# Performance work log

Measured on AMD Instinct MI355X. Metric: run time of the kernel, lower is better.

## Reference

```python
import jax, jax.numpy as jnp
from jax import lax
import numpy as np

D_MODEL = 1024
BATCH = 1
SEQ = 16384
DEPTH = 2
DEC_BATCH = 128
DEC_SEQ = 4
PAST_LEN = 16384

A_DK = 64
A_DV = 64
A_WIDTH = D_MODEL // 4
A_HEADS = A_WIDTH // A_DK
HGRN_CHUNK = 64
B_WIDTH = D_MODEL // 4
B_GROUPS = 4
CONV_WIDTH = 31
C_HEAD_DIM = 64
C_WIDTH = D_MODEL // 2
C_HEADS = C_WIDTH // C_HEAD_DIM
C_KV_HEADS = C_HEADS // 4
C_GROUP = C_HEADS // C_KV_HEADS
WINDOW = 128
ROPE_THETA = 10000.0
MIX_WIDTH = A_WIDTH + B_WIDTH + C_WIDTH
IN_COLS = 4 * A_WIDTH + 2 * B_WIDTH + C_WIDTH + 2 * C_KV_HEADS * C_HEAD_DIM
D_FF = -(-(8 * D_MODEL) // (3 * 256)) * 256
PLE_DIM = 256
EPS = 1e-6


def _rmsnorm(x, g):
    xf = x.astype(jnp.float32)
    y = xf * lax.rsqrt(jnp.mean(xf * xf, axis=-1, keepdims=True) + EPS)
    return (y * g.astype(jnp.float32)).astype(x.dtype)


def _rope(x, pos):
    half = x.shape[-1] // 2
    inv = ROPE_THETA ** (-jnp.arange(half, dtype=jnp.float32) / half)
    ang = pos[:, None] * inv[None, :]
    cos = jnp.cos(ang)[:, None, :]
    sin = jnp.sin(ang)[:, None, :]
    xf = x.astype(jnp.float32)
    x1, x2 = xf[..., :half], xf[..., half:]
    return jnp.concatenate([x1 * cos - x2 * sin, x2 * cos + x1 * sin], axis=-1).astype(x.dtype)


def _hgrn_chunk(S, xs):
    q, k, v, g = xs
    C = q.shape[1]
    G = jnp.cumsum(g, axis=1)
    causal = jnp.tril(jnp.ones((C, C), dtype=bool))[None, :, :, None, None]
    decay = jnp.exp(jnp.where(causal, G[:, :, None] - G[:, None, :], -jnp.inf))
    att = jnp.einsum('bthk,btshk,bshk->bhts', q, decay, k)
    o = jnp.einsum('bhts,bshv->bthv', att, v) + jnp.einsum('bthk,bhkv->bthv', q * jnp.exp(G), S)
    G_end = G[:, -1]
    S = jnp.exp(G_end)[..., None] * S + jnp.einsum('bshk,bshv->bhkv', k * jnp.exp(G_end[:, None] - G), v)
    return S, o


def _hgrn(S0, q, k, v, g):
    B, T, H, _ = q.shape
    C = min(HGRN_CHUNK, T)
    n = T // C

    def chunks(a):
        return a.reshape(B, n, C, H, a.shape[-1]).swapaxes(0, 1)

    S, o = lax.scan(_hgrn_chunk, S0, (chunks(q), chunks(k), chunks(v), chunks(g)))
    return S, o.swapaxes(0, 1).reshape(B, T, H, -1)


def _conv_module(u, buf, w, b, ln_g, ln_b):
    B, T, Cw = u.shape
    xpad = jnp.concatenate([buf.astype(u.dtype), u], axis=1)
    y = lax.conv_general_dilated(xpad, w[:, None, :].astype(u.dtype), (1,), 'VALID',
                                 dimension_numbers=('NWC', 'WIO', 'NWC'), feature_group_count=Cw)
    y = y.astype(jnp.float32) + b.astype(jnp.float32)
    yg = y.reshape(B, T, B_GROUPS, Cw // B_GROUPS)
    mu = jnp.mean(yg, axis=-1, keepdims=True)
    var = jnp.mean(jnp.square(yg - mu), axis=-1, keepdims=True)
    y = ((yg - mu) * lax.rsqrt(var + EPS)).reshape(B, T, Cw) * ln_g.astype(jnp.float32) + ln_b.astype(jnp.float32)
    return jax.nn.silu(y).astype(u.dtype), xpad[:, -(CONV_WIDTH - 1):]


def _sink_attention(q, k, v, mask, sinks):
    s = jnp.einsum('...qhgd,...khd->...hgqk', q, k).astype(jnp.float32) * (C_HEAD_DIM ** -0.5)
    s = jnp.where(mask[..., None, None, :, :], s, -jnp.inf)
    sink = sinks.astype(jnp.float32).reshape(C_KV_HEADS, C_GROUP)[:, :, None, None]
    m = jnp.maximum(jnp.max(s, axis=-1, keepdims=True), sink)
    p = jnp.exp(s - m)
    p = p / (jnp.sum(p, axis=-1, keepdims=True) + jnp.exp(sink - m))
    return jnp.einsum('...hgqk,...khd->...qhgd', p.astype(v.dtype), v)


def _swa_prompt(q, k, v, sinks):
    B, T = q.shape[:2]
    nb = T // WINDOW
    qb = q.reshape(B, nb, WINDOW, C_KV_HEADS, C_GROUP, C_HEAD_DIM)

    def band(a):
        ab = a.reshape(B, nb, WINDOW, C_KV_HEADS, C_HEAD_DIM)
        prev = jnp.pad(ab[:, :-1], ((0, 0), (1, 0), (0, 0), (0, 0), (0, 0)))
        return jnp.concatenate([prev, ab], axis=2)

    i = jnp.arange(WINDOW)[:, None]
    j = jnp.arange(2 * WINDOW)[None, :]
    rel = WINDOW + i - j
    key_pos = jnp.arange(nb)[:, None, None] * WINDOW - WINDOW + j[None]
    mask = (rel >= 0) & (rel <= WINDOW) & (key_pos >= 0)
    o = _sink_attention(qb, band(k), band(v), mask, sinks)
    return o.reshape(B, T, C_WIDTH)


def _swa_sample(q, k, v, kbuf, vbuf, start, sinks):
    B, T = q.shape[:2]
    w_buf = kbuf.shape[1]
    k_all = jnp.concatenate([kbuf.astype(k.dtype), k], axis=1)
    v_all = jnp.concatenate([vbuf.astype(v.dtype), v], axis=1)
    q_pos = start + jnp.arange(T)
    k_pos = start - w_buf + jnp.arange(w_buf + T)
    rel = q_pos[:, None] - k_pos[None, :]
    mask = (rel >= 0) & (rel <= WINDOW)
    o = _sink_attention(q.reshape(B, T, C_KV_HEADS, C_GROUP, C_HEAD_DIM), k_all, v_all, mask, sinks)
    return o.reshape(B, T, C_WIDTH), k_all[:, -w_buf:], v_all[:, -w_buf:]


def _layer(x, p, start, s_hgrn, conv_buf, kbuf, vbuf, lb, wl):
    (w_in, a_onorm, conv_w, conv_b, conv_ln_g, conv_ln_b, q_norm, k_norm, sinks, w_out,
     norm_mix, norm_ffn, w_gate, w_up, w_down, ple_norm, w_ple_gate, w_ple_proj) = wl
    B, T, _ = x.shape
    f32 = jnp.float32
    z = _rmsnorm(x, norm_mix) @ w_in
    kv_w = C_KV_HEADS * C_HEAD_DIM
    sizes = [A_WIDTH] * 4 + [B_WIDTH] * 2 + [C_WIDTH, kv_w, kv_w]
    aq, af, ai, ag, bu, bg, cq, ck, cv = jnp.split(z, np.cumsum(sizes)[:-1].tolist(), axis=-1)

    def heads(a, d):
        return a.reshape(B, T, -1, d)

    zf = af.astype(f32)
    logf = jnp.logaddexp(jnp.log(lb), jnp.log1p(-lb) + jax.nn.log_sigmoid(zf))
    kin = (1.0 - lb) * jax.nn.sigmoid(-zf)
    if s_hgrn is None:
        s_hgrn = jnp.zeros((B, A_HEADS, A_DK, A_DV), f32)
    s_new, oa = _hgrn(s_hgrn.astype(f32), heads(aq.astype(f32), A_DK), heads(kin, A_DK),
                      heads(ai.astype(f32), A_DV), heads(logf, A_DK))
    oa = _rmsnorm(oa, a_onorm) * jax.nn.silu(heads(ag.astype(f32), A_DV))
    oa = oa.reshape(B, T, A_WIDTH).astype(x.dtype)

    u = bu * jax.nn.sigmoid(bg)
    if conv_buf is None:
        conv_buf = jnp.zeros((B, CONV_WIDTH - 1, B_WIDTH), u.dtype)
    ob, conv_new = _conv_module(u, conv_buf, conv_w, conv_b, conv_ln_g, conv_ln_b)

    pos = start + jnp.arange(T, dtype=f32)
    q = _rope(_rmsnorm(heads(cq, C_HEAD_DIM), q_norm), pos)
    k = _rope(_rmsnorm(heads(ck, C_HEAD_DIM), k_norm), pos)
    v = heads(cv, C_HEAD_DIM)
    if kbuf is None:
        oc = _swa_prompt(q, k, v, sinks)
        k_new, v_new = k[:, -WINDOW:], v[:, -WINDOW:]
    else:
        oc, k_new, v_new = _swa_sample(q, k, v, kbuf, vbuf, start, sinks)

    h = x + jnp.concatenate([oa, ob, oc], axis=-1) @ w_out
    hn = _rmsnorm(h, norm_ffn)
    h = h + (jax.nn.silu(hn @ w_gate) * (hn @ w_up)) @ w_down
    gate = jax.nn.sigmoid(_rmsnorm(h, ple_norm) @ w_ple_gate)
    h = h + gate * (p.astype(h.dtype) @ w_ple_proj)
    return h, s_new, conv_new, k_new, v_new


def setup_inputs(seed: int = 0) -> dict:
    key = jax.random.key(seed)
    ks = jax.random.split(key, 32)
    f32 = jnp.float32
    w_buf = min(WINDOW, PAST_LEN)

    def nrm(k, shape, s):
        return s * jax.random.normal(k, shape, f32)

    return {
        'x_prompt': nrm(ks[0], (BATCH, SEQ, D_MODEL), 1.0),
        'x_sample': nrm(ks[1], (DEC_BATCH, DEC_SEQ, D_MODEL), 1.0),
        'state_hgrn': nrm(ks[2], (DEPTH, DEC_BATCH, A_HEADS, A_DK, A_DV), 0.5),
        'state_conv': nrm(ks[3], (DEPTH, DEC_BATCH, CONV_WIDTH - 1, B_WIDTH), 0.5),
        'cache_swa_k': nrm(ks[4], (DEPTH, DEC_BATCH, w_buf, C_KV_HEADS, C_HEAD_DIM), 1.0),
        'cache_swa_v': nrm(ks[5], (DEPTH, DEC_BATCH, w_buf, C_KV_HEADS, C_HEAD_DIM), 1.0),
        'p_prompt': nrm(ks[6], (DEPTH, BATCH, SEQ, PLE_DIM), 1.0),
        'p_sample': nrm(ks[7], (DEPTH, DEC_BATCH, DEC_SEQ, PLE_DIM), 1.0),
        'a_lower': nrm(ks[8], (DEPTH, A_WIDTH), 1.0),
        'w_in': nrm(ks[9], (DEPTH, D_MODEL, IN_COLS), D_MODEL ** -0.5),
        'a_onorm': 1.0 + nrm(ks[10], (DEPTH, A_DV), 0.05),
        'conv_w': nrm(ks[11], (DEPTH, CONV_WIDTH, B_WIDTH), CONV_WIDTH ** -0.5),
        'conv_b': nrm(ks[12], (DEPTH, B_WIDTH), 0.01),
        'conv_ln_g': 1.0 + nrm(ks[13], (DEPTH, B_WIDTH), 0.05),
        'conv_ln_b': nrm(ks[14], (DEPTH, B_WIDTH), 0.01),
        'q_norm': 1.0 + nrm(ks[15], (DEPTH, C_HEAD_DIM), 0.05),
        'k_norm': 1.0 + nrm(ks[16], (DEPTH, C_HEAD_DIM), 0.05),
        'sinks': nrm(ks[17], (DEPTH, C_HEADS), 0.5),
        'w_out': nrm(ks[18], (DEPTH, MIX_WIDTH, D_MODEL), MIX_WIDTH ** -0.5),
        'norm_mix': 1.0 + nrm(ks[19], (DEPTH, D_MODEL), 0.05),
        'norm_ffn': 1.0 + nrm(ks[20], (DEPTH, D_MODEL), 0.05),
        'w_gate': nrm(ks[21], (DEPTH, D_MODEL, D_FF), D_MODEL ** -0.5),
        'w_up': nrm(ks[22], (DEPTH, D_MODEL, D_FF), D_MODEL ** -0.5),
        'w_down': nrm(ks[23], (DEPTH, D_FF, D_MODEL), D_FF ** -0.5),
        'ple_norm': 1.0 + nrm(ks[24], (DEPTH, D_MODEL), 0.05),
        'w_ple_gate': nrm(ks[25], (DEPTH, D_MODEL, D_MODEL), D_MODEL ** -0.5),
        'w_ple_proj': nrm(ks[26], (DEPTH, PLE_DIM, D_MODEL), PLE_DIM ** -0.5),
    }


def reference(x_prompt, x_sample, state_hgrn, state_conv, cache_swa_k, cache_swa_v, p_prompt, p_sample,
              a_lower, w_in, a_onorm, conv_w, conv_b, conv_ln_g, conv_ln_b, q_norm, k_norm, sinks, w_out,
              norm_mix, norm_ffn, w_gate, w_up, w_down, ple_norm, w_ple_gate, w_ple_proj):
    lbs = jnp.cumsum(jax.nn.softmax(a_lower.astype(jnp.float32), axis=0), axis=0)
    lbs = lbs - lbs[0:1]
    hp, hs = x_prompt, x_sample
    sp_h, sp_c, sp_k, sp_v = [], [], [], []
    ss_h, ss_c, ss_k, ss_v = [], [], [], []
    for l in range(DEPTH):
        wl = (w_in[l], a_onorm[l], conv_w[l], conv_b[l], conv_ln_g[l], conv_ln_b[l], q_norm[l], k_norm[l],
              sinks[l], w_out[l], norm_mix[l], norm_ffn[l], w_gate[l], w_up[l], w_down[l], ple_norm[l],
              w_ple_gate[l], w_ple_proj[l])
        hp, a1, a2, a3, a4 = _layer(hp, p_prompt[l], 0, None, None, None, None, lbs[l], wl)
        hs, b1, b2, b3, b4 = _layer(hs, p_sample[l], PAST_LEN, state_hgrn[l], state_conv[l],
                                    cache_swa_k[l], cache_swa_v[l], lbs[l], wl)
        sp_h.append(a1); sp_c.append(a2); sp_k.append(a3); sp_v.append(a4)
        ss_h.append(b1); ss_c.append(b2); ss_k.append(b3); ss_v.append(b4)
    return (hp, hs,
            jnp.stack(sp_h), jnp.stack(sp_c), jnp.stack(sp_k), jnp.stack(sp_v),
            jnp.stack(ss_h), jnp.stack(ss_c), jnp.stack(ss_k), jnp.stack(ss_v))
```

## Files before the change

### kernel.hip

```cpp
#include <hip/hip_runtime.h>
#include <hip/hip_cooperative_groups.h>
#include <cstdio>
#include <cstdint>
namespace cg = cooperative_groups;
namespace pg8 {
#define PG8_LAS __attribute__((address_space(3)))
typedef unsigned short bf16_t;
typedef short bf16x8 __attribute__((ext_vector_type(8)));
typedef float f32x4 __attribute__((ext_vector_type(4)));
typedef unsigned u32x4 __attribute__((ext_vector_type(4)));
constexpr int BM = 256, BK = 64, HALF = 128, HTB = HALF * BK * 2  , STAGE_BYTES = 8 * HTB, NXCD = 8, WGM = 8;

__host__ __device__ __forceinline__ int lds_byte(int r, int c) { const int st = (r >> 4) * 2 + (c >> 5), rr = r & 15, cc = c & 31, ob = rr * 64 + cc * 2; return st * 1024 + (ob ^ (((ob >> 9) & 1) << 5)); }
__host__ __device__ __forceinline__ void stage_rc(int b, int& R, int& C) { const int st = b / 1024, sb = b % 1024, swz = sb ^ (((sb >> 9) & 1) << 5); R = (st >> 1) * 16 + swz / 64; C = (st & 1) * 32 + (swz % 64) / 2; }
__host__ __device__ __forceinline__ int perm32(int rho) { const int n = rho >> 4, i = rho & 15; return 8 * (i >> 2) + 4 * n + (i & 3); }

struct Unit { int pm, pn; };
struct Gemm { const bf16_t* A; const bf16_t* Bt; int M, N, K; };

struct StaticOrder {
    int nM, nN, nwg, G, c;
    __host__ __device__ void init(int M, int N, int G_, int c_) { nM = M / BM; nN = N / BM; nwg = nM * nN; G = G_; c = c_; }
    __host__ __device__ bool next(int i, Unit& u) const {
        const long L = (long)i * G + c; if (L >= nwg) return false;
// ... 176 lines not shown
#define XB_TOPGEN   3392
#define XCD_BAR_WORDS 3456
#define XB_SPIN_CAP (1u << 18)

__device__ __forceinline__ unsigned xb_ld(unsigned* p)              { return __hip_atomic_load(p, __ATOMIC_RELAXED, __HIP_MEMORY_SCOPE_AGENT); }
__device__ __forceinline__ unsigned xb_add(unsigned* p, unsigned v) { return __hip_atomic_fetch_add(p, v, __ATOMIC_RELAXED, __HIP_MEMORY_SCOPE_AGENT); }
__device__ __forceinline__ unsigned xb_xcc_id() { return (unsigned)__builtin_amdgcn_s_getreg((3 << 11) | 20) & 0xFu; }
#define XB_SPIN(cond, bar) do { unsigned _sp = 0; while (cond) { __builtin_amdgcn_s_sleep(1); \
    if ((++_sp & 255u) == 0u) { if (xb_ld(&(bar)[XB_TMO])) break; if (_sp > XB_SPIN_CAP) { atomicAdd(&(bar)[XB_TMO], 1u); break; } } } } while (0)

struct XcdBarrier {
    unsigned* bar; unsigned x; int wv;
    volatile LAS unsigned* st;
};

__device__ __forceinline__ XcdBarrier xcd_barrier_post(unsigned* bar, volatile LAS unsigned* st) {
    XcdBarrier b; b.bar = bar; b.x = xb_xcc_id(); b.st = st;
    if (threadIdx.x == 0) (void)xb_add(&bar[XB_XCNT(b.x)], 1u);
    return b;
}
__device__ __forceinline__ void xcd_barrier_complete(unsigned* bar, unsigned x, unsigned& nloc, unsigned& nx) {
    const unsigned G = gridDim.x * gridDim.y * gridDim.z;
    unsigned sum, cnt, mine, sp = 0u;
    for (;;) {
        sum = 0u; cnt = 0u; mine = 0u;
#pragma unroll
        for (unsigned j = 0; j < 16; ++j) { const unsigned c = xb_ld(&bar[XB_XCNT(j)]); sum += c; cnt += (c > 0u) ? 1u : 0u; mine = (j == x) ? c : mine; }
        if (sum == G) break;
        __builtin_amdgcn_s_sleep(1);
        if ((++sp & 255u) == 0u) { if (xb_ld(&bar[XB_TMO])) break; if (sp > XB_SPIN_CAP) { atomicAdd(&bar[XB_TMO], 1u); break; } }
    }
    nloc = mine > 0u ? mine : 1u; nx = cnt > 0u ? cnt : 1u;
}

__device__ __forceinline__ void xcd_barrier(const XcdBarrier& b) {
    asm volatile("s_waitcnt vmcnt(0)" ::: "memory");
    __syncthreads();
    unsigned xm_ = ~0u; asm volatile("" : "+s"(xm_));
    int xw_ = b.wv; asm volatile("" : "+s"(xw_));
    if (xw_ == 0 && __builtin_amdgcn_mbcnt_hi(xm_, __builtin_amdgcn_mbcnt_lo(xm_, 0u)) == 0u) {
        unsigned* bar = b.bar;
        __builtin_amdgcn_s_waitcnt(0);
        unsigned nloc = b.st[0], nx = b.st[1];
        if (nloc == 0u) { xcd_barrier_complete(bar, b.x, nloc, nx); b.st[0] = nloc; b.st[1] = nx; }
        const unsigned old = xb_add(&bar[XB_XSUB(b.x)], 1u);
        const unsigned gen = old / nloc;
        if (old + 1u == (gen + 1u) * nloc) {
            __builtin_amdgcn_fence(__ATOMIC_RELEASE, "agent");
            asm volatile("s_waitcnt vmcnt(0)" ::: "memory");
            const unsigned og = xb_add(&bar[XB_TOP], 1u);
            const unsigned tg = og / nx;
            if (og + 1u == (tg + 1u) * nx) xb_add(&bar[XB_TOPGEN], 1u);
            else XB_SPIN(xb_ld(&bar[XB_TOPGEN]) == tg, bar);
            __builtin_amdgcn_fence(__ATOMIC_ACQUIRE, "agent");
            xb_add(&bar[XB_XGEN(b.x)], 1u);
            asm volatile("s_waitcnt vmcnt(0)" ::: "memory");
        } else {
            XB_SPIN(xb_ld(&bar[XB_XGEN(b.x)]) == gen, bar);
            __builtin_amdgcn_fence(__ATOMIC_ACQUIRE, "agent");
            asm volatile("s_waitcnt vmcnt(0)" ::: "memory");
        }
    }
    __syncthreads();
}

struct EpiZ {
    static constexpr bool PERM = true, AFTER_DRAIN = false;
    bf16_t* O; int ldc; const float* ss;
    __device__ __forceinline__ void operator()(const f32x4 (&acc)[2][2][4][2], const Unit& u, int wr, int wc, int fr, int fq) const {
        const int row0 = u.pm * 256 + wr * 64 + fr, col0 = u.pn * 256 + wc * 32 + 8 * fq;
#pragma unroll
        for (int ai = 0; ai < 2; ++ai)
#pragma unroll
            for (int m = 0; m < 4; ++m) {
                const int row = row0 + ai * 128 + m * 16; const float r = rsqrtf(ss[row] * (1.0f / DM) + EPS);
                bf16_t* rowp = O + (size_t)row * ldc + col0;
#pragma unroll
                for (int bj = 0; bj < 2; ++bj) { const f32x4 v0 = acc[ai][bj][m][0] * r, v1 = acc[ai][bj][m][1] * r;
                    u32x4 w; w.x = cvt_pk_bf16(v0[0], v0[1]); w.y = cvt_pk_bf16(v0[2], v0[3]); w.z = cvt_pk_bf16(v1[0], v1[1]); w.w = cvt_pk_bf16(v1[2], v1[3]);
                    *(u32x4*)(rowp + bj * 128) = w; }
            }
    }
};
struct EpiGU {
    static constexpr bool PERM = true, AFTER_DRAIN = false;
    bf16_t* O; const float* ss;
    __device__ __forceinline__ void operator()(const f32x4 (&acc)[2][2][4][2], const Unit& u, int wr, int wc, int fr, int fq) const {
        const int row0 = u.pm * 256 + wr * 64 + fr, col0 = u.pn * 128 + wc * 32 + 8 * fq;
#pragma unroll
        for (int ai = 0; ai < 2; ++ai)
#pragma unroll
            for (int m = 0; m < 4; ++m) {
                const int row = row0 + ai * 128 + m * 16; const float r = rsqrtf(ss[row] * (1.0f / DM) + EPS);
                float o[8];
#pragma unroll
                for (int n = 0; n < 2; ++n)
#pragma unroll
                    for (int e = 0; e < 4; ++e) { const float g = acc[ai][0][m][n][e] * r, up = acc[ai][1][m][n][e] * r; o[n * 4 + e] = siluf_(g) * up; }
                u32x4 w; w.x = cvt_pk_bf16(o[0], o[1]); w.y = cvt_pk_bf16(o[2], o[3]); w.z = cvt_pk_bf16(o[4], o[5]); w.w = cvt_pk_bf16(o[6], o[7]);
                *(u32x4*)(O + (size_t)row * DFF + col0) = w;
            }
    }
};
struct EpiRes {
    static constexpr bool PERM = false, AFTER_DRAIN = false;
    const bf16_t* res; bf16_t* Ob; float* ss;
    __device__ __forceinline__ void operator()(const f32x4 (&acc)[2][2][4][2], const Unit& u, int wr, int wc, int fr, int fq) const {
        const int row0 = u.pm * 256 + wr * 64 + fr, col0 = u.pn * 256 + wc * 32 + 4 * fq;
        u32x2 rw[2][4][2][2];
#pragma unroll
        for (int ai = 0; ai < 2; ++ai)
#pragma unroll
            for (int m = 0; m < 4; ++m)
#pragma unroll
                for (int bj = 0; bj < 2; ++bj)
#pragma unroll
                    for (int n = 0; n < 2; ++n) rw[ai][m][bj][n] = *(const u32x2*)(res + (size_t)(row0 + ai * 128 + m * 16) * DM + col0 + bj * 128 + n * 16);
#pragma unroll
        for (int ai = 0; ai < 2; ++ai)
#pragma unroll
            for (int m = 0; m < 4; ++m) {
                const int row = row0 + ai * 128 + m * 16; const size_t off = (size_t)row * DM + col0; float sq = 0.f;
#pragma unroll
                for (int bj = 0; bj < 2; ++bj)
#pragma unroll
                    for (int n = 0; n < 2; ++n) { const size_t o2 = off + bj * 128 + n * 16;
                        const u32x2 r2 = rw[ai][m][bj][n];
                        f32x4 v = acc[ai][bj][m][n]; v[0] += __uint_as_float(r2.x << 16); v[1] += __uint_as_float(r2.x & 0xffff0000u); v[2] += __uint_as_float(r2.y << 16); v[3] += __uint_as_float(r2.y & 0xffff0000u);
                        u32x2 w; w.x = cvt_pk_bf16(v[0], v[1]); w.y = cvt_pk_bf16(v[2], v[3]); *(u32x2*)(Ob + o2) = w;
                        sq += (v[0] * v[0] + v[1] * v[1]) + (v[2] * v[2] + v[3] * v[3]); }
                sq += __shfl_xor(sq, 16); sq += __shfl_xor(sq, 32);
                if (fq == 0) unsafeAtomicAdd(ss + row, sq);
            }
    }
};
struct EpiGate {
    static constexpr bool PERM = false, AFTER_DRAIN = false;
    bf16_t* Gt; const float* ss;
    __device__ __forceinline__ void operator()(const f32x4 (&acc)[2][2][4][2], const Unit& u, int wr, int wc, int fr, int fq) const {
        const int row0 = u.pm * 256 + wr * 64 + fr, col0 = u.pn * 256 + wc * 32 + 4 * fq;
#pragma unroll
        for (int ai = 0; ai < 2; ++ai)
#pragma unroll
            for (int m = 0; m < 4; ++m) {
                const int row = row0 + ai * 128 + m * 16; const size_t off = (size_t)row * DM + col0; const float r = rsqrtf(ss[row] * (1.0f / DM) + EPS);
#pragma unroll
                for (int bj = 0; bj < 2; ++bj)
#pragma unroll
                    for (int n = 0; n < 2; ++n) { const f32x4 a = acc[ai][bj][m][n] * r;
                        u32x2 w; w.x = cvt_pk_bf16(sigmoidf_(a[0]), sigmoidf_(a[1])); w.y = cvt_pk_bf16(sigmoidf_(a[2]), sigmoidf_(a[3]));
                        *(u32x2*)(Gt + off + bj * 128 + n * 16) = w; }
            }
    }
};
struct EpiOut {
    static constexpr bool PERM = false, AFTER_DRAIN = false;
    const bf16_t* Gt; const bf16_t* res; float* Y; bf16_t* Ob; float* ss; int final_;
    __device__ __forceinline__ void operator()(const f32x4 (&acc)[2][2][4][2], const Unit& u, int wr, int wc, int fr, int fq) const {
        const int row0 = u.pm * 256 + wr * 64 + fr, col0 = u.pn * 256 + wc * 32 + 4 * fq;
#pragma unroll
        for (int ai = 0; ai < 2; ++ai) {
            u32x2 rw[4][2][2], gw[4][2][2];
#pragma unroll
            for (int m = 0; m < 4; ++m)
#pragma unroll
                for (int bj = 0; bj < 2; ++bj)
#pragma unroll
                    for (int n = 0; n < 2; ++n) { const size_t o2 = (size_t)(row0 + ai * 128 + m * 16) * DM + col0 + bj * 128 + n * 16; rw[m][bj][n] = *(const u32x2*)(res + o2); gw[m][bj][n] = *(const u32x2*)(Gt + o2); }
#pragma unroll
            for (int m = 0; m < 4; ++m) {
                const int row = row0 + ai * 128 + m * 16; const size_t off = (size_t)row * DM + col0; float sq = 0.f;
#pragma unroll
                for (int bj = 0; bj < 2; ++bj)
#pragma unroll
                    for (int n = 0; n < 2; ++n) { const size_t o2 = off + bj * 128 + n * 16;
                        const u32x2 r2 = rw[m][bj][n], g2 = gw[m][bj][n];
                        const f32x4 a = acc[ai][bj][m][n]; f32x4 v;
                        v[0] = __uint_as_float(r2.x << 16) + __uint_as_float(g2.x << 16) * a[0]; v[1] = __uint_as_float(r2.x & 0xffff0000u) + __uint_as_float(g2.x & 0xffff0000u) * a[1];
                        v[2] = __uint_as_float(r2.y << 16) + __uint_as_float(g2.y << 16) * a[2]; v[3] = __uint_as_float(r2.y & 0xffff0000u) + __uint_as_float(g2.y & 0xffff0000u) * a[3];
                        if (final_) *(f32x4*)(Y + o2) = v;
                        else { u32x2 w; w.x = cvt_pk_bf16(v[0], v[1]); w.y = cvt_pk_bf16(v[2], v[3]); *(u32x2*)(Ob + o2) = w; }
                        sq += (v[0] * v[0] + v[1] * v[1]) + (v[2] * v[2] + v[3] * v[3]); }
                if (!final_) { sq += __shfl_xor(sq, 16); sq += __shfl_xor(sq, 32); if (fq == 0) unsafeAtomicAdd(ss + row, sq); }
            }
        }
    }
};

template <class Epi>
__device__ __forceinline__ void small_gemm(LAS unsigned char* lds, const bf16_t* A, const bf16_t* Bt, int K, const Epi& E, int bid, int tid, int lane, int wave) {
    if (bid >= 256) return;
    const int r0 = 64 * (bid >> 5), c0 = 32 * (bid & 31), fr = lane & 15, g = lane >> 4, kw = K >> 3;
    f32x4 acc[4][2];
#pragma unroll
    for (int m = 0; m < 4; ++m) { acc[m][0] = (f32x4){0.f, 0.f, 0.f, 0.f}; acc[m][1] = (f32x4){0.f, 0.f, 0.f, 0.f}; }
    const bf16_t* ap = A + (size_t)(r0 + fr) * K + wave * kw + 8 * g;
    const bf16_t* bp = Bt + (size_t)(c0 + fr) * K + wave * kw + 8 * g;
#pragma unroll 4
    for (int ks = 0; ks < kw; ks += 32) {
        bf16x8 a[4], b[2];
#pragma unroll
        for (int m = 0; m < 4; ++m) a[m] = *(const bf16x8*)(ap + (size_t)m * 16 * K + ks);
#pragma unroll
        for (int n = 0; n < 2; ++n) b[n] = *(const bf16x8*)(bp + (size_t)n * 16 * K + ks);
#pragma unroll
        for (int m = 0; m < 4; ++m)
#pragma unroll
            for (int n = 0; n < 2; ++n) acc[m][n] = __builtin_amdgcn_mfma_f32_16x16x32_bf16(a[m], b[n], acc[m][n], 0, 0, 0);
    }
    LAS float* P = (LAS float*)lds + wave * (64 * 33);
    LSYNC();
#pragma unroll
    for (int m = 0; m < 4; ++m)
#pragma unroll
        for (int n = 0; n < 2; ++n)
#pragma unroll
            for (int r = 0; r < 4; ++r) P[(16 * m + 4 * g + r) * 33 + 16 * n + fr] = acc[m][n][r];
    LSYNC();
    const int row = tid >> 3, c4 = (tid & 7) * 4;
    f32x4 v = (f32x4){0.f, 0.f, 0.f, 0.f};
#pragma unroll
    for (int w2 = 0; w2 < 8; ++w2) { const LAS float* q = (const LAS float*)lds + w2 * (64 * 33) + row * 33 + c4; v[0] += q[0]; v[1] += q[1]; v[2] += q[2]; v[3] += q[3]; }
    LSYNC();
    E.apply(r0 + row, c0 + c4, v, tid);
}
struct SEpiRes {
    const bf16_t* res; bf16_t* Ob; float* ss;
    __device__ __forceinline__ void apply(int row, int col, f32x4 v, int tid) const {
        const size_t o = (size_t)row * DM + col; const u32x2 rw = *(const u32x2*)(res + o);
        v[0] += __uint_as_float(rw.x << 16); v[1] += __uint_as_float(rw.x & 0xffff0000u); v[2] += __uint_as_float(rw.y << 16); v[3] += __uint_as_float(rw.y & 0xffff0000u);
        u32x2 w; w.x = cvt_pk_bf16(v[0], v[1]); w.y = cvt_pk_bf16(v[2], v[3]); *(u32x2*)(Ob + o) = w;
        float sq = (v[0] * v[0] + v[1] * v[1]) + (v[2] * v[2] + v[3] * v[3]);
        sq += __shfl_xor(sq, 1); sq += __shfl_xor(sq, 2); sq += __shfl_xor(sq, 4);
        if ((tid & 7) == 0) unsafeAtomicAdd(ss + row, sq);
    }
};
struct SEpiGate {
    bf16_t* Gt; const float* ss;
    __device__ __forceinline__ void apply(int row, int col, f32x4 v, int tid) const {
        const float r = rsqrtf(ss[row] * (1.0f / DM) + EPS);
        u32x2 w; w.x = cvt_pk_bf16(sigmoidf_(v[0] * r), sigmoidf_(v[1] * r)); w.y = cvt_pk_bf16(sigmoidf_(v[2] * r), sigmoidf_(v[3] * r));
        *(u32x2*)(Gt + (size_t)row * DM + col) = w;
    }
};
struct SEpiOut {
    const bf16_t* Gt; const bf16_t* res; float* Y; bf16_t* Ob; float* ss; int final_;
    __device__ __forceinline__ void apply(int row, int col, f32x4 a, int tid) const {
        const size_t o = (size_t)row * DM + col; const u32x2 rw = *(const u32x2*)(res + o), gw = *(const u32x2*)(Gt + o); f32x4 v;
        v[0] = __uint_as_float(rw.x << 16) + __uint_as_float(gw.x << 16) * a[0]; v[1] = __uint_as_float(rw.x & 0xffff0000u) + __uint_as_float(gw.x & 0xffff0000u) * a[1];
        v[2] = __uint_as_float(rw.y << 16) + __uint_as_float(gw.y << 16) * a[2]; v[3] = __uint_as_float(rw.y & 0xffff0000u) + __uint_as_float(gw.y & 0xffff0000u) * a[3];
        if (final_) { *(f32x4*)(Y + o) = v; return; }
        u32x2 w; w.x = cvt_pk_bf16(v[0], v[1]); w.y = cvt_pk_bf16(v[2], v[3]); *(u32x2*)(Ob + o) = w;
        float sq = (v[0] * v[0] + v[1] * v[1]) + (v[2] * v[2] + v[3] * v[3]);
        sq += __shfl_xor(sq, 1); sq += __shfl_xor(sq, 2); sq += __shfl_xor(sq, 4);
        if ((tid & 7) == 0) unsafeAtomicAdd(ss + row, sq);
    }
};

__device__ __forceinline__ void transpose_item(const float* W, int K, int N, const float* gain, bf16_t* WT, int mode, LAS float* scr, int item, int lane) {
    const int nblk = N / 32, kb = item / nblk, nb = item % nblk, k0 = 64 * kb, n0 = 32 * nb;
    { const int kr = lane >> 3, nq = (lane & 7) * 4; f32x4 v[8]; float gv[8];
#pragma unroll
      for (int i = 0; i < 8; ++i) { v[i] = *(const f32x4*)(W + (size_t)(k0 + 8 * i + kr) * N + n0 + nq); gv[i] = gain ? gain[k0 + 8 * i + kr] : 1.0f; }
#pragma unroll
      for (int i = 0; i < 8; ++i) { LAS float* d = scr + (8 * i + kr) * 33 + nq; d[0] = v[i][0] * gv[i]; d[1] = v[i][1] * gv[i]; d[2] = v[i][2] * gv[i]; d[3] = v[i][3] * gv[i]; } }
    LDS_WAIT(); asm volatile("" ::: "memory");
    const int drow0 = (mode == 0) ? n0 : (256 * (n0 >> 7) + (n0 & 127) + (mode == 2 ? 128 : 0));
    const int c = lane & 7;
#pragma unroll
    for (int j = 0; j < 4; ++j) { const int n = (lane >> 3) + 8 * j; const LAS float* s = scr + (8 * c) * 33 + n;
        u32x4 o; o.x = cvt_pk_bf16(s[0 * 33], s[1 * 33]); o.y = cvt_pk_bf16(s[2 * 33], s[3 * 33]); o.z = cvt_pk_bf16(s[4 * 33], s[5 * 33]); o.w = cvt_pk_bf16(s[6 * 33], s[7 * 33]);
        *(u32x4*)(WT + (size_t)(drow0 + n) * K + k0 + 8 * c) = o; }
    LDS_WAIT(); asm volatile("" ::: "memory");
}

struct Args { const float* in[27]; float* out; unsigned char* ws; };
constexpr int PT_OFF = 131072 + 1024;
__device__ __forceinline__ int opaque(int x) { asm volatile("" : "+v"(x)); return x; }
__device__ __forceinline__ int lane_id_opaque() { unsigned m_ = ~0u; asm volatile("" : "+s"(m_)); return (int)__builtin_amdgcn_mbcnt_hi(m_, __builtin_amdgcn_mbcnt_lo(m_, 0u)); }
__device__ __forceinline__ const float* ptf(LAS unsigned char* lds, int i) {
    const unsigned long long v = ((LAS const unsigned long long*)(lds + PT_OFF))[i];
    const unsigned lo = __builtin_amdgcn_readfirstlane((unsigned)v), hi = __builtin_amdgcn_readfirstlane((unsigned)(v >> 32));
    return (const float*)(const __attribute__((address_space(1))) float*)(((unsigned long long)hi << 32) | lo);
}
#define IN(i) ptf(lds, (i))
#define OUTP ((float*)ptf(lds, 27))
#define WSP ((unsigned char*)ptf(lds, 28))

__device__ __forceinline__ void prologue(LAS unsigned char* lds, int wv) {
    { unsigned z_ = 0; asm volatile("" : "+s"(z_)); lds += z_; }
    int wave_ = wv; asm volatile("" : "+s"(wave_)); const int wave = wave_, lane = lane_id_opaque(), tid = wave * 64 + lane;
    const int G = gridDim.x, bid = blockIdx.x, gw = bid * 8 + wave, NGW = G * 8, gtid = bid * 512 + tid, NT = G * 512;
    unsigned char* ws = WSP;
    LAS float* scr = (LAS float*)(lds + wave * 16384);
    constexpr int I_IN = (DM / 64) * (INC / 32), I_SQ = (DM / 64) * (DM / 32), I_GU = (DM / 64) * (DFF / 32), I_D = (DFF / 64) * (DM / 32), I_PP = (PLE / 64) * (DM / 32);
    constexpr int I_LAYER = I_IN + I_SQ + 2 * I_GU + I_D + I_SQ + I_PP;
#pragma unroll 1
    for (int it = gw; it < 2 * I_LAYER; it += NGW) {
        const int l = it / I_LAYER; int r = it % I_LAYER;
        unsigned char* wl = ws + WS_W + (size_t)l * W_LAYER;
        if (r < I_IN) { transpose_item(IN(9) + (size_t)l * DM * INC, DM, INC, IN(19) + l * DM, (bf16_t*)(wl + W_IN), 0, scr, r, lane); continue; } r -= I_IN;
        if (r < I_SQ) { transpose_item(IN(18) + (size_t)l * DM * DM, DM, DM, nullptr, (bf16_t*)(wl + W_OUT), 0, scr, r, lane); continue; } r -= I_SQ;
        if (r < I_GU) { transpose_item(IN(21) + (size_t)l * DM * DFF, DM, DFF, IN(20) + l * DM, (bf16_t*)(wl + W_GU), 1, scr, r, lane); continue; } r -= I_GU;
        if (r < I_GU) { transpose_item(IN(22) + (size_t)l * DM * DFF, DM, DFF, IN(20) + l * DM, (bf16_t*)(wl + W_GU), 2, scr, r, lane); continue; } r -= I_GU;
        if (r < I_D) { transpose_item(IN(23) + (size_t)l * DFF * DM, DFF, DM, nullptr, (bf16_t*)(wl + W_D), 0, scr, r, lane); continue; } r -= I_D;
        if (r < I_SQ) { transpose_item(IN(25) + (size_t)l * DM * DM, DM, DM, IN(24) + l * DM, (bf16_t*)(wl + W_PG), 0, scr, r, lane); continue; } r -= I_SQ;
        transpose_item(IN(26) + (size_t)l * PLE * DM, PLE, DM, nullptr, (bf16_t*)(wl + W_PP), 0, scr, r, lane);
    }
    float* ss = (float*)(ws + WS_SS);
    bf16_t* bufA = (bf16_t*)(ws + WS_BUFA);
    const float* xP = IN(0); const float* xS = IN(1);
#pragma unroll 1
    for (int m0 = gw; m0 < MT; m0 += 2 * NGW) {
        f32x4 v[2][4];
#pragma unroll
        for (int q = 0; q < 2; ++q) { const int m = (m0 + q * NGW < MT) ? m0 + q * NGW : m0; const float* xr = (m < TP) ? xP + (size_t)m * DM : xS + (size_t)(m - TP) * DM;
#pragma unroll
            for (int j = 0; j < 4; ++j) v[q][j] = ((const f32x4*)xr)[lane + 64 * j]; }
#pragma unroll
        for (int q = 0; q < 2; ++q) { const int m = (m0 + q * NGW < MT) ? m0 + q * NGW : m0; float s = 0.f;
#pragma unroll
            for (int j = 0; j < 4; ++j) s += (v[q][j][0] * v[q][j][0] + v[q][j][1] * v[q][j][1]) + (v[q][j][2] * v[q][j][2] + v[q][j][3] * v[q][j][3]);
            s = wave_sum(s); if (lane == 0) ss[m] = s;
#pragma unroll
            for (int j = 0; j < 4; ++j) { u32x2 w; w.x = cvt_pk_bf16(v[q][j][0], v[q][j][1]); w.y = cvt_pk_bf16(v[q][j][2], v[q][j][3]); ((u32x2*)(bufA + (size_t)m * DM))[lane + 64 * j] = w; } }
    }
    bf16_t* pb = (bf16_t*)(ws + WS_PB);
    const float* pP = IN(6); const float* pS = IN(7);
#pragma unroll 1
    for (int idx0 = gw; idx0 < 2 * MT; idx0 += 8 * NGW) {
        f32x4 v[8];
#pragma unroll
        for (int q = 0; q < 8; ++q) { const int idx = (idx0 + q * NGW < 2 * MT) ? idx0 + q * NGW : idx0; const int l = idx / MT, m = idx % MT;
            const float* src = (m < TP) ? pP + ((size_t)l * TP + m) * PLE : pS + ((size_t)l * NSM + (m - TP)) * PLE; v[q] = ((const f32x4*)src)[lane]; }
#pragma unroll
        for (int q = 0; q < 8; ++q) { const int idx = (idx0 + q * NGW < 2 * MT) ? idx0 + q * NGW : idx0; const int l = idx / MT, m = idx % MT;
            u32x2 w; w.x = cvt_pk_bf16(v[q][0], v[q][1]); w.y = cvt_pk_bf16(v[q][2], v[q][3]); ((u32x2*)(pb + ((size_t)l * MT + m) * PLE))[lane] = w; }
    }
    float* rc = (float*)(ws + WS_ROPE); float* rs = rc + (size_t)NPOS * 32;
#pragma unroll 1
    for (int idx = gtid; idx < NPOS * 32; idx += NT) {
        const int pos = idx >> 5, d = idx & 31;
        const double inv = exp2(-(double)d * (13.287712379549449 / 32.0));
        double rev = (double)pos * inv * 0.15915494309189535; rev -= rint(rev);
        const float fr = (float)rev;
        rc[idx] = __builtin_amdgcn_cosf(fr); rs[idx] = __builtin_amdgcn_sinf(fr);
    }
    if (gtid < 256) { float* lb = (float*)(ws + WS_LB); const float* al = IN(8); const float a0 = al[gtid], a1 = al[256 + gtid]; lb[gtid] = 0.f; lb[256 + gtid] = 1.0f / (1.0f + expf(a0 - a1)); }
#pragma unroll 1
    for (int idx = gtid; idx < 5 * MT; idx += NT) ss[MT + idx] = 0.f;
}

__device__ __forceinline__ void hgrn_gates(float z, float lb, float& logf_, float& kin) {
    const float e = __expf(-fabsf(z));
    const float inv = __builtin_amdgcn_rcpf(1.0f + e);
    const float big = inv, small = e * inv;
    const float sp = (z >= 0.f) ? big : small;
    const float sn = (z >= 0.f) ? small : big;
    kin = (1.0f - lb) * sn;
    if (lb > 0.f) logf_ = __logf(lb + (1.0f - lb) * sp);
    else logf_ = fminf(z, 0.f) - __logf(1.0f + e);
}

#define HGRN_G(zbase, lbv, tot) \
    float Gl[8], kin[8]; float Gend = 0.f, Gref = 0.f; { float run = 0.f; \
    _Pragma("unroll") for (int i = 0; i < 8; ++i) { float g; hgrn_gates(bf2f((zbase)[(size_t)(8 * wave + i) * INC + ZF]), lbv, g, kin[i]); run += g; Gl[i] = run; } \
    (tot)[wave * 64 + lane] = run; LSYNC(); float off = 0.f; \
    _Pragma("unroll") for (int w2 = 0; w2 < 8; ++w2) { const float t = (tot)[w2 * 64 + lane]; if (w2 < wave) off += t; if (w2 < 4) Gref += t; Gend += t; } \
    _Pragma("unroll") for (int i = 0; i < 8; ++i) Gl[i] += off; }

#define HGRN_G2(zf, lbv, tot) \
    float Gl[8], kin[8]; float Gend = 0.f, Gref = 0.f; { float run = 0.f; \
    _Pragma("unroll") for (int i = 0; i < 8; ++i) { float g; hgrn_gates((zf)[i], lbv, g, kin[i]); run += g; Gl[i] = run; } \
    (tot)[wave * 64 + lane] = run; LSYNC(); float off = 0.f; \
    _Pragma("unroll") for (int w2 = 0; w2 < 8; ++w2) { const float t = (tot)[w2 * 64 + lane]; if (w2 < wave) off += t; if (w2 < 4) Gref += t; Gend += t; } \
    _Pragma("unroll") for (int i = 0; i < 8; ++i) Gl[i] += off; }
__device__ __forceinline__ void hgrn_ds_item(const unsigned (&zfu)[8], const unsigned (&vi)[8], const float* lbp, float* dS, float* dvec, LAS unsigned char* lds, int c, int h, int tid, int lane, int wave) {
    LAS bf16_t* KTt = (LAS bf16_t*)lds;
    LAS bf16_t* Vt = KTt + 64 * 72;
    LAS float* TOT = (LAS float*)(Vt + 64 * 72);
    float zf[8];
#pragma unroll
    for (int i = 0; i < 8; ++i) zf[i] = __uint_as_float(zfu[i] << 16);
    const float lbv = lbp[h * 64 + lane];
    LSYNC();
    HGRN_G2(zf, lbv, TOT)
    { float kt[8];
#pragma unroll
      for (int i = 0; i < 8; ++i) kt[i] = kin[i] * __expf(Gend - Gl[i]);
      u32x4 kw; kw.x = cvt_pk_bf16(kt[0], kt[1]); kw.y = cvt_pk_bf16(kt[2], kt[3]); kw.z = cvt_pk_bf16(kt[4], kt[5]); kw.w = cvt_pk_bf16(kt[6], kt[7]);
      u32x4 vw; vw.x = vi[0] | (vi[1] << 16); vw.y = vi[2] | (vi[3] << 16); vw.z = vi[4] | (vi[5] << 16); vw.w = vi[6] | (vi[7] << 16);
      *(LAS u32x4*)(KTt + lane * 72 + 8 * wave) = kw; *(LAS u32x4*)(Vt + lane * 72 + 8 * wave) = vw; }
    if (wave == 0) dvec[(c * 4 + h) * 64 + lane] = __expf(Gend);
    LSYNC();
    const int fr = lane & 15, g = lane >> 4, kt4 = wave >> 1, vt0 = 2 * (wave & 1);
    f32x4 acc[2] = {(f32x4){0.f, 0.f, 0.f, 0.f}, (f32x4){0.f, 0.f, 0.f, 0.f}};
#pragma unroll
    for (int ks = 0; ks < 2; ++ks) {
        const bf16x8 kb = *(const LAS bf16x8*)(KTt + (16 * kt4 + fr) * 72 + 32 * ks + 8 * g);
#pragma unroll
        for (int n = 0; n < 2; ++n) { const bf16x8 va = *(const LAS bf16x8*)(Vt + (16 * (vt0 + n) + fr) * 72 + 32 * ks + 8 * g);
            acc[n] = __builtin_amdgcn_mfma_f32_16x16x32_bf16(va, kb, acc[n], 0, 0, 0); }
    }
    float* dst = dS + (size_t)(c * 4 + h) * 4096 + (16 * kt4 + fr) * 64 + 4 * g;
#pragma unroll
    for (int n = 0; n < 2; ++n) *(f32x4*)(dst + 16 * (vt0 + n)) = acc[n];
}

__device__ __forceinline__ void hgrn_out_item(const bf16_t* z, const float* lbp, const float* dS, const float* onorm, bf16_t* mix, LAS unsigned char* lds, int c, int hp, int tid, int lane, int wave) {
    const int hh = wave >> 2, wq = wave & 3, h = 2 * hp + hh, fr = lane & 15, g = lane >> 4;
    LAS bf16_t* QT = (LAS bf16_t*)(lds + hh * 46080);
    LAS bf16_t* KT = QT + 4608;
    LAS bf16_t* QS = KT + 4608;
    LAS bf16_t* Vt = QS + 4608;
    LAS bf16_t* St = Vt + 4608;
    LAS float* TOT = (LAS float*)(lds + 92160) + hh * 256;
    const bf16_t* zb = z + (size_t)(64 * c + 16 * wq) * INC + h * 64 + lane;
    unsigned zfu[16], zqu[16], ziu[16];
#pragma unroll
    for (int i = 0; i < 16; ++i) { zfu[i] = zb[(size_t)i * INC + ZF]; zqu[i] = zb[(size_t)i * INC + ZQ]; ziu[i] = zb[(size_t)i * INC + ZI]; }
    f32x4 sv[4];
#pragma unroll
    for (int j4 = 0; j4 < 4; ++j4) sv[j4] = *(const f32x4*)(dS + (size_t)(c * 4 + h) * 4096 + j4 * 1024 + (wq * 64 + lane) * 4);
    const size_t mt = (size_t)(64 * c + 16 * wq + fr);
    u32x2 gz[4];
#pragma unroll
    for (int vt = 0; vt < 4; ++vt) gz[vt] = *(const u32x2*)(z + mt * INC + ZG + h * 64 + 16 * vt + 4 * g);
    const float lbv = lbp[h * 64 + lane];
    LSYNC();
    float Gl[16], kin[16];
    { float run = 0.f;
#pragma unroll
      for (int i = 0; i < 16; ++i) { float gg; hgrn_gates(__uint_as_float(zfu[i] << 16), lbv, gg, kin[i]); run += gg; Gl[i] = run; }
      TOT[wq * 64 + lane] = run; }
    LSYNC();
    float off = 0.f, Gref = 0.f;
#pragma unroll
    for (int w2 = 0; w2 < 4; ++w2) { const float t = TOT[w2 * 64 + lane]; if (w2 < wq) off += t; if (w2 < 2) Gref += t; }
    const float eref = __expf(Gref);
#pragma unroll
    for (int i = 0; i < 16; ++i) { const float G = Gl[i] + off, q = __uint_as_float(zqu[i] << 16); const int s = 16 * wq + i;
        const float e1 = __expf(fminf(fmaxf(G - Gref, -80.f), 80.f)), e2 = __builtin_amdgcn_rcpf(e1);
        const unsigned w01 = cvt_pk_bf16(q * e1, kin[i] * e2);
        QT[s * 72 + lane] = (bf16_t)(w01 & 0xffffu); KT[s * 72 + lane] = (bf16_t)(w01 >> 16);
        QS[s * 72 + lane] = (bf16_t)(cvt_pk_bf16(q * e1 * eref, 0.f) & 0xffffu); }
    { u32x4 v0, v1; v0.x = ziu[0] | (ziu[1] << 16); v0.y = ziu[2] | (ziu[3] << 16); v0.z = ziu[4] | (ziu[5] << 16); v0.w = ziu[6] | (ziu[7] << 16);
      v1.x = ziu[8] | (ziu[9] << 16); v1.y = ziu[10] | (ziu[11] << 16); v1.z = ziu[12] | (ziu[13] << 16); v1.w = ziu[14] | (ziu[15] << 16);
      *(LAS u32x4*)(Vt + lane * 72 + 16 * wq) = v0; *(LAS u32x4*)(Vt + lane * 72 + 16 * wq + 8) = v1; }
#pragma unroll
    for (int j4 = 0; j4 < 4; ++j4) { const int e = j4 * 1024 + (wq * 64 + lane) * 4, k = e >> 6, v = e & 63;
#pragma unroll
        for (int i = 0; i < 4; ++i) St[(v + i) * 72 + k] = (bf16_t)(cvt_pk_bf16(sv[j4][i], 0.f) & 0xffffu); }
    LSYNC();
    const int tt = wq;
    bf16x8 qb0 = *(const LAS bf16x8*)(QT + (16 * tt + fr) * 72 + 8 * g), qb1 = *(const LAS bf16x8*)(QT + (16 * tt + fr) * 72 + 32 + 8 * g);
    f32x4 at[4];
#pragma unroll
    for (int st = 0; st < 4; ++st) {
        at[st] = (f32x4){0.f, 0.f, 0.f, 0.f};
        if (st <= tt) {
            const bf16x8 k0 = *(const LAS bf16x8*)(KT + (16 * st + fr) * 72 + 8 * g), k1 = *(const LAS bf16x8*)(KT + (16 * st + fr) * 72 + 32 + 8 * g);
            f32x4 acc = (f32x4){0.f, 0.f, 0.f, 0.f};
            acc = __builtin_amdgcn_mfma_f32_16x16x32_bf16(k0, qb0, acc, 0, 0, 0);
            acc = __builtin_amdgcn_mfma_f32_16x16x32_bf16(k1, qb1, acc, 0, 0, 0);
            if (st == tt) {
#pragma unroll
                for (int r = 0; r < 4; ++r) acc[r] = (4 * g + r <= fr) ? acc[r] : 0.f; }
            at[st] = acc;
        }
    }
    f32x4 o[4];
#pragma unroll
    for (int vt = 0; vt < 4; ++vt) o[vt] = (f32x4){0.f, 0.f, 0.f, 0.f};
#pragma unroll
    for (int u = 0; u < 2; ++u) {
        if (2 * u <= tt) {
            u32x4 pw; pw.x = cvt_pk_bf16(at[2 * u][0], at[2 * u][1]); pw.y = cvt_pk_bf16(at[2 * u][2], at[2 * u][3]);
            pw.z = cvt_pk_bf16(at[2 * u + 1][0], at[2 * u + 1][1]); pw.w = cvt_pk_bf16(at[2 * u + 1][2], at[2 * u + 1][3]);
            const bf16x8 pf = __builtin_bit_cast(bf16x8, pw);
#pragma unroll
            for (int vt = 0; vt < 4; ++vt) {
                const LAS bf16_t* vp = Vt + (16 * vt + fr) * 72 + 32 * u + 4 * g;
                u32x4 vw; const u32x2 lo = *(const LAS u32x2*)vp, hi = *(const LAS u32x2*)(vp + 16); vw.x = lo.x; vw.y = lo.y; vw.z = hi.x; vw.w = hi.y;
                o[vt] = __builtin_amdgcn_mfma_f32_16x16x32_bf16(__builtin_bit_cast(bf16x8, vw), pf, o[vt], 0, 0, 0);
            }
        }
    }
#pragma unroll
    for (int ks = 0; ks < 2; ++ks) {
        const bf16x8 qs = *(const LAS bf16x8*)(QS + (16 * tt + fr) * 72 + 32 * ks + 8 * g);
#pragma unroll
        for (int vt = 0; vt < 4; ++vt) { const bf16x8 sa = *(const LAS bf16x8*)(St + (16 * vt + fr) * 72 + 32 * ks + 8 * g);
            o[vt] = __builtin_amdgcn_mfma_f32_16x16x32_bf16(sa, qs, o[vt], 0, 0, 0); }
    }
    float sq = 0.f;
#pragma unroll
    for (int vt = 0; vt < 4; ++vt) sq += (o[vt][0] * o[vt][0] + o[vt][1] * o[vt][1]) + (o[vt][2] * o[vt][2] + o[vt][3] * o[vt][3]);
    sq += __shfl_xor(sq, 16); sq += __shfl_xor(sq, 32);
    const float rn = rsqrtf(sq * (1.0f / 64.0f) + EPS);
#pragma unroll
    for (int vt = 0; vt < 4; ++vt) {
        const f32x4 nv = *(const f32x4*)(onorm + 16 * vt + 4 * g);
        const float g0 = __uint_as_float(gz[vt].x << 16), g1 = __uint_as_float(gz[vt].x & 0xffff0000u), g2 = __uint_as_float(gz[vt].y << 16), g3 = __uint_as_float(gz[vt].y & 0xffff0000u);
        u32x2 w; w.x = cvt_pk_bf16(o[vt][0] * rn * nv[0] * siluf_(g0), o[vt][1] * rn * nv[1] * siluf_(g1)); w.y = cvt_pk_bf16(o[vt][2] * rn * nv[2] * siluf_(g2), o[vt][3] * rn * nv[3] * siluf_(g3));
        *(u32x2*)(mix + mt * DM + h * 64 + 16 * vt + 4 * g) = w;
    }
}

__device__ __forceinline__ void hgrn_sample_item(const bf16_t* z, const float* lbp, const float* S0, float* Sout, const float* onorm, bf16_t* mix, LAS unsigned char* lds, int b, int hp, int tid, int lane, int wave) {
    LAS float* F = (LAS float*)lds; LAS float* KI = F + 512; LAS float* Q = KI + 512; LAS float* V = Q + 512;
    LAS float* RED = V + 512;
    const int hh = wave >> 2, kq = wave & 3, h = 2 * hp + hh;
    float S[16];
    { const float* sp = S0 + (size_t)h * 4096 + (16 * kq) * 64 + lane;
#pragma unroll
      for (int i = 0; i < 16; ++i) S[i] = sp[i * 64]; }
    const int t0 = tid >> 7, hk = tid & 127;
    const bf16_t* zr = z + ((size_t)TP + 4 * b + t0) * INC + hp * 128 + hk;
    const float zf = bf2f(zr[ZF]), q0 = bf2f(zr[ZQ]), vi = bf2f(zr[ZI]); const float lb = lbp[hp * 128 + hk];
    LSYNC();
    { const float e = __expf(-fabsf(zf)); const float sp = (zf >= 0.f) ? 1.0f / (1.0f + e) : e / (1.0f + e); const float sn = (zf >= 0.f) ? e / (1.0f + e) : 1.0f / (1.0f + e);
      F[tid] = lb + (1.0f - lb) * sp; KI[tid] = (1.0f - lb) * sn; Q[tid] = q0; V[tid] = vi; }
    LSYNC();
#pragma unroll
    for (int t = 0; t < 4; ++t) {
        const float vt = V[t * 128 + hh * 64 + lane]; float part = 0.f;
#pragma unroll
        for (int i = 0; i < 16; ++i) { const int k = t * 128 + hh * 64 + 16 * kq + i; S[i] = F[k] * S[i] + KI[k] * vt; part += S[i] * Q[k]; }
// ... 447 lines not shown
```

Measured before the change: 1.268 ms.

## Rework GEMM epilogues and HGRN gate exponentials, drop global address-space cast

```diff
diff --git a/kernel.hip b/kernel.hip
--- a/kernel.hip
+++ b/kernel.hip
@@ -282,6 +282,7 @@
             }
     }
 };
+typedef float f32x2 __attribute__((ext_vector_type(2)));
 struct EpiGU {
     static constexpr bool PERM = true, AFTER_DRAIN = false;
     bf16_t* O; const float* ss;
@@ -292,12 +293,19 @@
 #pragma unroll
             for (int m = 0; m < 4; ++m) {
                 const int row = row0 + ai * 128 + m * 16; const float r = rsqrtf(ss[row] * (1.0f / DM) + EPS);
-                float o[8];
+                const float rn = r * -1.44269504f, r2 = r * r;
+                unsigned w4[4];
 #pragma unroll
                 for (int n = 0; n < 2; ++n)
 #pragma unroll
-                    for (int e = 0; e < 4; ++e) { const float g = acc[ai][0][m][n][e] * r, up = acc[ai][1][m][n][e] * r; o[n * 4 + e] = siluf_(g) * up; }
-                u32x4 w; w.x = cvt_pk_bf16(o[0], o[1]); w.y = cvt_pk_bf16(o[2], o[3]); w.z = cvt_pk_bf16(o[4], o[5]); w.w = cvt_pk_bf16(o[6], o[7]);
+                    for (int e = 0; e < 4; e += 2) {
+                        const f32x2 g2 = (f32x2){acc[ai][0][m][n][e], acc[ai][0][m][n][e + 1]}, u2 = (f32x2){acc[ai][1][m][n][e], acc[ai][1][m][n][e + 1]};
+                        const f32x2 t = g2 * rn; f32x2 ex; ex.x = __builtin_amdgcn_exp2f(t.x); ex.y = __builtin_amdgcn_exp2f(t.y);
+                        const f32x2 d = ex + 1.0f; f32x2 rc; rc.x = __builtin_amdgcn_rcpf(d.x); rc.y = __builtin_amdgcn_rcpf(d.y);
+                        const f32x2 o = (g2 * u2) * (rc * r2);
+                        w4[n * 2 + (e >> 1)] = cvt_pk_bf16(o.x, o.y);
+                    }
+                u32x4 w; w.x = w4[0]; w.y = w4[1]; w.z = w4[2]; w.w = w4[3];
                 *(u32x4*)(O + (size_t)row * DFF + col0) = w;
             }
     }
@@ -307,15 +315,6 @@
     const bf16_t* res; bf16_t* Ob; float* ss;
     __device__ __forceinline__ void operator()(const f32x4 (&acc)[2][2][4][2], const Unit& u, int wr, int wc, int fr, int fq) const {
         const int row0 = u.pm * 256 + wr * 64 + fr, col0 = u.pn * 256 + wc * 32 + 4 * fq;
-        u32x2 rw[2][4][2][2];
-#pragma unroll
-        for (int ai = 0; ai < 2; ++ai)
-#pragma unroll
-            for (int m = 0; m < 4; ++m)
-#pragma unroll
-                for (int bj = 0; bj < 2; ++bj)
-#pragma unroll
-                    for (int n = 0; n < 2; ++n) rw[ai][m][bj][n] = *(const u32x2*)(res + (size_t)(row0 + ai * 128 + m * 16) * DM + col0 + bj * 128 + n * 16);
 #pragma unroll
         for (int ai = 0; ai < 2; ++ai)
 #pragma unroll
@@ -325,8 +324,8 @@
                 for (int bj = 0; bj < 2; ++bj)
 #pragma unroll
                     for (int n = 0; n < 2; ++n) { const size_t o2 = off + bj * 128 + n * 16;
-                        const u32x2 r2 = rw[ai][m][bj][n];
-                        f32x4 v = acc[ai][bj][m][n]; v[0] += __uint_as_float(r2.x << 16); v[1] += __uint_as_float(r2.x & 0xffff0000u); v[2] += __uint_as_float(r2.y << 16); v[3] += __uint_as_float(r2.y & 0xffff0000u);
+                        const u32x2 rw = *(const u32x2*)(res + o2);
+                        f32x4 v = acc[ai][bj][m][n]; v[0] += __uint_as_float(rw.x << 16); v[1] += __uint_as_float(rw.x & 0xffff0000u); v[2] += __uint_as_float(rw.y << 16); v[3] += __uint_as_float(rw.y & 0xffff0000u);
                         u32x2 w; w.x = cvt_pk_bf16(v[0], v[1]); w.y = cvt_pk_bf16(v[2], v[3]); *(u32x2*)(Ob + o2) = w;
                         sq += (v[0] * v[0] + v[1] * v[1]) + (v[2] * v[2] + v[3] * v[3]); }
                 sq += __shfl_xor(sq, 16); sq += __shfl_xor(sq, 32);
@@ -359,14 +358,7 @@
     __device__ __forceinline__ void operator()(const f32x4 (&acc)[2][2][4][2], const Unit& u, int wr, int wc, int fr, int fq) const {
         const int row0 = u.pm * 256 + wr * 64 + fr, col0 = u.pn * 256 + wc * 32 + 4 * fq;
 #pragma unroll
-        for (int ai = 0; ai < 2; ++ai) {
-            u32x2 rw[4][2][2], gw[4][2][2];
-#pragma unroll
-            for (int m = 0; m < 4; ++m)
-#pragma unroll
-                for (int bj = 0; bj < 2; ++bj)
-#pragma unroll
-                    for (int n = 0; n < 2; ++n) { const size_t o2 = (size_t)(row0 + ai * 128 + m * 16) * DM + col0 + bj * 128 + n * 16; rw[m][bj][n] = *(const u32x2*)(res + o2); gw[m][bj][n] = *(const u32x2*)(Gt + o2); }
+        for (int ai = 0; ai < 2; ++ai)
 #pragma unroll
             for (int m = 0; m < 4; ++m) {
                 const int row = row0 + ai * 128 + m * 16; const size_t off = (size_t)row * DM + col0; float sq = 0.f;
@@ -374,16 +366,15 @@
                 for (int bj = 0; bj < 2; ++bj)
 #pragma unroll
                     for (int n = 0; n < 2; ++n) { const size_t o2 = off + bj * 128 + n * 16;
-                        const u32x2 r2 = rw[m][bj][n], g2 = gw[m][bj][n];
+                        const u32x2 rw = *(const u32x2*)(res + o2), gw = *(const u32x2*)(Gt + o2);
                         const f32x4 a = acc[ai][bj][m][n]; f32x4 v;
-                        v[0] = __uint_as_float(r2.x << 16) + __uint_as_float(g2.x << 16) * a[0]; v[1] = __uint_as_float(r2.x & 0xffff0000u) + __uint_as_float(g2.x & 0xffff0000u) * a[1];
-                        v[2] = __uint_as_float(r2.y << 16) + __uint_as_float(g2.y << 16) * a[2]; v[3] = __uint_as_float(r2.y & 0xffff0000u) + __uint_as_float(g2.y & 0xffff0000u) * a[3];
+                        v[0] = __uint_as_float(rw.x << 16) + __uint_as_float(gw.x << 16) * a[0]; v[1] = __uint_as_float(rw.x & 0xffff0000u) + __uint_as_float(gw.x & 0xffff0000u) * a[1];
+                        v[2] = __uint_as_float(rw.y << 16) + __uint_as_float(gw.y << 16) * a[2]; v[3] = __uint_as_float(rw.y & 0xffff0000u) + __uint_as_float(gw.y & 0xffff0000u) * a[3];
                         if (final_) *(f32x4*)(Y + o2) = v;
                         else { u32x2 w; w.x = cvt_pk_bf16(v[0], v[1]); w.y = cvt_pk_bf16(v[2], v[3]); *(u32x2*)(Ob + o2) = w; }
                         sq += (v[0] * v[0] + v[1] * v[1]) + (v[2] * v[2] + v[3] * v[3]); }
                 if (!final_) { sq += __shfl_xor(sq, 16); sq += __shfl_xor(sq, 32); if (fq == 0) unsafeAtomicAdd(ss + row, sq); }
             }
-        }
     }
 };
 
@@ -481,7 +472,7 @@
 __device__ __forceinline__ const float* ptf(LAS unsigned char* lds, int i) {
     const unsigned long long v = ((LAS const unsigned long long*)(lds + PT_OFF))[i];
     const unsigned lo = __builtin_amdgcn_readfirstlane((unsigned)v), hi = __builtin_amdgcn_readfirstlane((unsigned)(v >> 32));
-    return (const float*)(const __attribute__((address_space(1))) float*)(((unsigned long long)hi << 32) | lo);
+    return (const float*)(((unsigned long long)hi << 32) | lo);
 }
 #define IN(i) ptf(lds, (i))
 #define OUTP ((float*)ptf(lds, 27))
@@ -637,13 +628,11 @@
     float off = 0.f, Gref = 0.f;
 #pragma unroll
     for (int w2 = 0; w2 < 4; ++w2) { const float t = TOT[w2 * 64 + lane]; if (w2 < wq) off += t; if (w2 < 2) Gref += t; }
-    const float eref = __expf(Gref);
 #pragma unroll
     for (int i = 0; i < 16; ++i) { const float G = Gl[i] + off, q = __uint_as_float(zqu[i] << 16); const int s = 16 * wq + i;
-        const float e1 = __expf(fminf(fmaxf(G - Gref, -80.f), 80.f)), e2 = __builtin_amdgcn_rcpf(e1);
-        const unsigned w01 = cvt_pk_bf16(q * e1, kin[i] * e2);
-        QT[s * 72 + lane] = (bf16_t)(w01 & 0xffffu); KT[s * 72 + lane] = (bf16_t)(w01 >> 16);
-        QS[s * 72 + lane] = (bf16_t)(cvt_pk_bf16(q * e1 * eref, 0.f) & 0xffffu); }
+        QT[s * 72 + lane] = (bf16_t)(cvt_pk_bf16(q * __expf(fminf(G - Gref, 80.f)), 0.f) & 0xffffu);
+        KT[s * 72 + lane] = (bf16_t)(cvt_pk_bf16(kin[i] * __expf(fminf(Gref - G, 80.f)), 0.f) & 0xffffu);
+        QS[s * 72 + lane] = (bf16_t)(cvt_pk_bf16(q * __expf(G), 0.f) & 0xffffu); }
     { u32x4 v0, v1; v0.x = ziu[0] | (ziu[1] << 16); v0.y = ziu[2] | (ziu[3] << 16); v0.z = ziu[4] | (ziu[5] << 16); v0.w = ziu[6] | (ziu[7] << 16);
       v1.x = ziu[8] | (ziu[9] << 16); v1.y = ziu[10] | (ziu[11] << 16); v1.z = ziu[12] | (ziu[13] << 16); v1.w = ziu[14] | (ziu[15] << 16);
       *(LAS u32x4*)(Vt + lane * 72 + 16 * wq) = v0; *(LAS u32x4*)(Vt + lane * 72 + 16 * wq + 8) = v1; }
```

New measurement: 1.265 ms (median of 2 runs). No clear change (-0.2%).
